# Kernel tuning notes

Hardware: AMD Instinct MI355X
Metric: run time of the kernel (lower is better)

## Reference

```python
import math
import jax
import jax.numpy as jnp
from jax import lax
import numpy as np

D_MODEL = 1024
BATCH = 4
SEQ = 8192
DEPTH = 2

HEAD_DIM = 64
EPS = 1e-6
NEG_INF = -1e30
GRID_W = 64
A_HEADS = 8
A_KV_HEADS = 2
A_GROUP = A_HEADS // A_KV_HEADS
Q_BLOCK = 128
ROPE_THETA = 10000.0
B_GROUPS = 3
B_HEADS_PER_GROUP = 4
B_HEADS = B_GROUPS * B_HEADS_PER_GROUP
B_WINDOWS = (128, 512, 2048)
B_DILATIONS = (1, 4, 16)
N_BUCKETS = 32
MAX_DISTANCE = 1024
C_HEADS = 8
C_HEAD_DIM = 64
C_INNER = C_HEADS * C_HEAD_DIM
C_GROUPS = 2
C_STATE = 128
C_CONV = 5
C_CHUNK = 128
A_Q = A_HEADS * HEAD_DIM
A_KV = A_KV_HEADS * HEAD_DIM
A_OUT = A_Q
B_QKV = B_HEADS * HEAD_DIM
B_OUT = B_HEADS_PER_GROUP * HEAD_DIM
C_BC = C_GROUPS * C_STATE
C_XBC = C_INNER + 2 * C_BC
N_BRANCH = 3
SPLIT_WIDTHS = (A_Q, A_KV, A_KV, A_OUT,
                B_QKV, B_QKV, B_QKV, B_OUT,
                C_INNER, C_INNER, C_BC, C_BC, C_HEADS, C_HEADS,
                N_BRANCH * D_MODEL)
D_IN_PROJ = sum(SPLIT_WIDTHS)
SPLIT_POINTS = tuple(int(v) for v in np.cumsum(SPLIT_WIDTHS)[:-1])


def rms_norm(x, w):
    xf = x.astype(jnp.float32)
    y = xf * lax.rsqrt(jnp.mean(xf * xf, axis=-1, keepdims=True) + EPS)
    return y.astype(x.dtype) * w.astype(x.dtype)


def axial_rope(x, row_idx, col_idx):
    half = x.shape[-1] // 2
    quarter = half // 2
    freqs = ROPE_THETA ** (-jnp.arange(quarter, dtype=jnp.float32) / quarter)

    def rotate(seg, pos):
        ang = pos.astype(jnp.float32)[:, None] * freqs
        cos = jnp.cos(ang)[:, None, :].astype(seg.dtype)
        sin = jnp.sin(ang)[:, None, :].astype(seg.dtype)
        a, b = seg[..., :quarter], seg[..., quarter:]
        return jnp.concatenate([a * cos - b * sin, b * cos + a * sin], axis=-1)

    return jnp.concatenate([rotate(x[..., :half], row_idx), rotate(x[..., half:], col_idx)], axis=-1)


def t5_bucket(rel):
    nb = N_BUCKETS // 2
    max_exact = nb // 2
    ret = jnp.where(rel > 0, nb, 0)
    n = jnp.abs(rel)
    nf = jnp.maximum(n, 1).astype(jnp.float32)
    large = max_exact + (jnp.log(nf / max_exact) / math.log(MAX_DISTANCE / max_exact)
                         * (nb - max_exact)).astype(jnp.int32)
    large = jnp.minimum(large, nb - 1)
    return ret + jnp.where(n < max_exact, n, large)


def mixer_a(q, k, v, q_norm, k_norm, row_idx, col_idx):
    Bsz, S, _ = q.shape
    q = axial_rope(rms_norm(q.reshape(Bsz, S, A_HEADS, HEAD_DIM), q_norm), row_idx, col_idx)
    k = axial_rope(rms_norm(k.reshape(Bsz, S, A_KV_HEADS, HEAD_DIM), k_norm), row_idx, col_idx)
    v = v.reshape(Bsz, S, A_KV_HEADS, HEAD_DIM)
    n_qb = S // Q_BLOCK
    qb = q.reshape(Bsz, n_qb, Q_BLOCK, A_KV_HEADS, A_GROUP, HEAD_DIM).transpose(1, 0, 3, 4, 2, 5)
    k = k.transpose(0, 2, 1, 3)
    v = v.transpose(0, 2, 1, 3)
    scale = HEAD_DIM ** -0.5

    def block(qblk):
        s = jnp.einsum('bkgqe,bkse->bkgqs', qblk, k, preferred_element_type=jnp.float32) * scale
        p = jax.nn.softmax(s, axis=-1)
        return jnp.einsum('bkgqs,bkse->bkgqe', p.astype(v.dtype), v)

    o = lax.map(block, qb)
    return o.transpose(1, 0, 4, 2, 3, 5).reshape(Bsz, S, A_OUT)


def dilated_group_attention(q, k, v, bias_table, dilation, side):
    Bsz, S, H, E = q.shape
    M = S // dilation
    nb = -(-M // side)
    Mp = nb * side

    def phases(t):
        return t.reshape(Bsz, M, dilation, H, E).transpose(0, 2, 3, 1, 4)

    qd = jnp.pad(phases(q), ((0, 0), (0, 0), (0, 0), (0, Mp - M), (0, 0)))
    qd = qd.reshape(Bsz, dilation, H, nb, side, E)

    def band(t):
        t = jnp.pad(phases(t), ((0, 0), (0, 0), (0, 0), (side, side + Mp - M), (0, 0)))
        t = t.reshape(Bsz, dilation, H, nb + 2, side, E)
        return jnp.concatenate([t[:, :, :, :-2], t[:, :, :, 1:-1], t[:, :, :, 2:]], axis=4)

    kw, vw = band(k), band(v)
    qi = jnp.arange(side)[:, None]
    kk = jnp.arange(3 * side)[None, :]
    rel = kk - side - qi
    m_k = jnp.arange(nb)[:, None, None] * side + kk[None] - side
    valid = (jnp.abs(rel) <= side)[None] & (m_k >= 0) & (m_k < M)
    bias = bias_table[t5_bucket(rel * dilation)].transpose(2, 0, 1)
    s = jnp.einsum('bdhnqe,bdhnke->bdhnqk', qd, kw, preferred_element_type=jnp.float32) * (E ** -0.5)
    s = s + bias[None, None, :, None].astype(jnp.float32)
    s = jnp.where(valid, s, NEG_INF)
    mx = jnp.max(s, axis=-1, keepdims=True)
    e = jnp.exp(s - mx)
    den = jnp.sum(e, axis=-1, keepdims=True)
    p = e / den
    lse = (mx + jnp.log(den))[..., 0]
    o = jnp.einsum('bdhnqk,bdhnke->bdhnqe', p.astype(v.dtype), vw)
    o = o.reshape(Bsz, dilation, H, Mp, E)[:, :, :, :M].transpose(0, 3, 1, 2, 4).reshape(Bsz, S, H, E)
    lse = lse.reshape(Bsz, dilation, H, Mp)[..., :M].transpose(0, 3, 1, 2).reshape(Bsz, S, H)
    return o, lse


def mixer_b(q, k, v, q_norm, k_norm, rel_bias):
    Bsz, S, _ = q.shape
    shp = (Bsz, S, B_GROUPS, B_HEADS_PER_GROUP, HEAD_DIM)
    q = rms_norm(q.reshape(shp), q_norm)
    k = rms_norm(k.reshape(shp), k_norm)
    v = v.reshape(shp)
    outs, lses = [], []
    for g in range(B_GROUPS):
        d = B_DILATIONS[g]
        side = B_WINDOWS[g] // (2 * d)
        tbl = rel_bias[:, g * B_HEADS_PER_GROUP:(g + 1) * B_HEADS_PER_GROUP]
        o, l = dilated_group_attention(q[:, :, g], k[:, :, g], v[:, :, g], tbl, d, side)
        outs.append(o)
        lses.append(l)
    w = jax.nn.softmax(jnp.stack(lses, axis=0), axis=0)
    o = jnp.sum(w[..., None].astype(outs[0].dtype) * jnp.stack(outs, axis=0), axis=0)
    return o.reshape(Bsz, S, B_OUT)


def segsum(x):
    T = x.shape[-1]
    xr = jnp.broadcast_to(x[..., None], x.shape + (T,))
    strict = jnp.tril(jnp.ones((T, T), dtype=bool), -1)
    cs = jnp.cumsum(jnp.where(strict, xr, 0.0), axis=-2)
    return jnp.where(jnp.tril(jnp.ones((T, T), dtype=bool)), cs, -jnp.inf)


def ssd_chunked(xdt, a, Bm, Cm):
    b, l, h, p = xdt.shape
    n = Bm.shape[-1]
    c = l // C_CHUNK
    x = xdt.astype(jnp.float32).reshape(b, c, C_CHUNK, h, p)
    Bc = Bm.astype(jnp.float32).reshape(b, c, C_CHUNK, h, n)
    Cc = Cm.astype(jnp.float32).reshape(b, c, C_CHUNK, h, n)
    A = a.astype(jnp.float32).reshape(b, c, C_CHUNK, h).transpose(0, 3, 1, 2)
    A_cs = jnp.cumsum(A, axis=-1)
    Lm = jnp.exp(segsum(A))
    CB = jnp.einsum('bclhn,bcshn->bhcls', Cc, Bc)
    y_diag = jnp.einsum('bhcls,bcshp->bclhp', CB * Lm, x)
    decay_states = jnp.exp(A_cs[..., -1:] - A_cs)
    states = jnp.einsum('bclhn,bhcl,bclhp->bchpn', Bc, decay_states, x)
    states = jnp.concatenate([jnp.zeros_like(states[:, :1]), states], axis=1)
    decay_chunk = jnp.exp(segsum(jnp.pad(A_cs[..., -1], ((0, 0), (0, 0), (1, 0)))))
    states = jnp.einsum('bhzc,bchpn->bzhpn', decay_chunk, states)[:, :-1]
    y_off = jnp.einsum('bclhn,bchpn,bhcl->bclhp', Cc, states, jnp.exp(A_cs))
    return (y_diag + y_off).reshape(b, l, h, p)


def mixer_c(xc, zc, bc, cc, dtf, dtb, conv_w, conv_b, a_log, dt_bias, d_skip, norm_w):
    Bsz, S, _ = xc.shape
    xbc = jnp.concatenate([xc, bc, cc], axis=-1)
    xbc = lax.conv_general_dilated(xbc, conv_w[:, None, :].astype(xbc.dtype), (1,),
                                   [(C_CONV // 2, C_CONV // 2)],
                                   dimension_numbers=('NWC', 'WIO', 'NWC'),
                                   feature_group_count=C_XBC)
    xbc = jax.nn.silu(xbc + conv_b.astype(xbc.dtype))
    xs, Bm, Cm = jnp.split(xbc, [C_INNER, C_INNER + C_BC], axis=-1)
    xs = xs.reshape(Bsz, S, C_HEADS, C_HEAD_DIM)
    rep = C_HEADS // C_GROUPS
    Bm = jnp.repeat(Bm.reshape(Bsz, S, C_GROUPS, C_STATE), rep, axis=2)
    Cm = jnp.repeat(Cm.reshape(Bsz, S, C_GROUPS, C_STATE), rep, axis=2)
    A = -jnp.exp(a_log.astype(jnp.float32))
    dt_f = jax.nn.softplus(dtf.astype(jnp.float32) + dt_bias[0].astype(jnp.float32))
    dt_b = jax.nn.softplus(dtb.astype(jnp.float32) + dt_bias[1].astype(jnp.float32))
    y_f = ssd_chunked(xs * dt_f[..., None], dt_f * A[0], Bm, Cm)
    flip = lambda t: jnp.flip(t, axis=1)
    y_b = flip(ssd_chunked(flip(xs * dt_b[..., None]), flip(dt_b * A[1]), flip(Bm), flip(Cm)))
    y = y_f + y_b + d_skip.astype(jnp.float32)[:, None] * xs
    y = y.reshape(Bsz, S, C_INNER).astype(xc.dtype)
    return rms_norm(y * jax.nn.silu(zc), norm_w)


def setup_inputs(seed: int = 0) -> dict:
    key = jax.random.key(seed)
    ks = jax.random.split(key, 24)
    f32 = jnp.float32

    def nrm(k, shape, s):
        return jax.random.normal(k, shape, f32) * s

    x = nrm(ks[0], (BATCH, SEQ, D_MODEL), 1.0)
    c = nrm(ks[1], (BATCH, D_MODEL), 1.0)
    norm_w = 1.0 + nrm(ks[2], (DEPTH, D_MODEL), 0.1)
    w_ada = nrm(ks[3], (DEPTH, D_MODEL, 3 * D_MODEL), 0.5 * D_MODEL ** -0.5)
    b_ada = nrm(ks[4], (DEPTH, 3 * D_MODEL), 0.02)
    w_in = nrm(ks[5], (DEPTH, D_MODEL, D_IN_PROJ), D_MODEL ** -0.5)
    b_gate = nrm(ks[6], (DEPTH, N_BRANCH * D_MODEL), 0.1)
    q_norm_a = 1.0 + nrm(ks[7], (DEPTH, HEAD_DIM), 0.1)
    k_norm_a = 1.0 + nrm(ks[8], (DEPTH, HEAD_DIM), 0.1)
    q_norm_b = 1.0 + nrm(ks[9], (DEPTH, HEAD_DIM), 0.1)
    k_norm_b = 1.0 + nrm(ks[10], (DEPTH, HEAD_DIM), 0.1)
    rel_bias = nrm(ks[11], (N_BUCKETS, B_HEADS), 0.5)
    conv_w = nrm(ks[12], (DEPTH, C_CONV, C_XBC), C_CONV ** -0.5)
    conv_b = nrm(ks[13], (DEPTH, C_XBC), 0.02)
    a_log = jnp.log(jax.random.uniform(ks[14], (DEPTH, 2, C_HEADS), f32, 1.0, 16.0))
    dt0 = jnp.exp(jax.random.uniform(ks[15], (DEPTH, 2, C_HEADS), f32, math.log(1e-3), math.log(1e-1)))
    dt_bias = dt0 + jnp.log(-jnp.expm1(-dt0))
    d_skip = 1.0 + nrm(ks[16], (DEPTH, C_HEADS), 0.1)
    ssm_norm_w = 1.0 + nrm(ks[17], (DEPTH, C_INNER), 0.1)
    w_proj_a = nrm(ks[18], (DEPTH, A_OUT, D_MODEL), A_OUT ** -0.5)
    w_proj_b = nrm(ks[19], (DEPTH, B_OUT, D_MODEL), B_OUT ** -0.5)
    w_proj_c = nrm(ks[20], (DEPTH, C_INNER, D_MODEL), C_INNER ** -0.5)
    w_out = nrm(ks[21], (DEPTH, D_MODEL, D_MODEL), D_MODEL ** -0.5)
    return {"x": x, "c": c, "norm_w": norm_w, "w_ada": w_ada, "b_ada": b_ada,
            "w_in": w_in, "b_gate": b_gate, "q_norm_a": q_norm_a, "k_norm_a": k_norm_a,
            "q_norm_b": q_norm_b, "k_norm_b": k_norm_b, "rel_bias": rel_bias,
            "conv_w": conv_w, "conv_b": conv_b, "a_log": a_log, "dt_bias": dt_bias,
# ... rest of the reference not shown
```

## Files before the change

kernel.hip:

```cpp
#include <hip/hip_runtime.h>
#include <hip/hip_cooperative_groups.h>
#include <cstdint>
#include <cstdio>
namespace cg = cooperative_groups;

typedef unsigned short bf16_t;
typedef short bf16x8 __attribute__((ext_vector_type(8)));
typedef short v4i16 __attribute__((ext_vector_type(4)));
typedef float f32x2 __attribute__((ext_vector_type(2)));
typedef float f32x4 __attribute__((ext_vector_type(4)));
typedef float f32x16 __attribute__((ext_vector_type(16)));
typedef unsigned u32x2 __attribute__((ext_vector_type(2)));
typedef unsigned u32x4 __attribute__((ext_vector_type(4)));
typedef __bf16 bf16x2_t __attribute__((ext_vector_type(2)));
#define LDSAS __attribute__((address_space(3)))
#define VTID ((int)(threadIdx.x & 255u))
__device__ __forceinline__ int vblk_() { int h_ = threadIdx.x >> 8; asm volatile("" : "+v"(h_)); return __builtin_amdgcn_readfirstlane(2 * (int)blockIdx.x + h_); }
#define VBLK vblk_()
#define VGRID ((int)(2u * gridDim.x))
constexpr int HALF_LDS = 73728, LDS_TOTAL = 147456;

constexpr int SEQ = 8192, DM = 1024, NBATCH = 4, NBH = 2, TP = NBH * SEQ, DEPTH = 2;
constexpr int NP = 8704;
constexpr float EPS = 1e-6f;
constexpr float LOG2E = 1.4426950408889634f, LN2 = 0.6931471805599453f;
constexpr int NSEG = 16, SEGLEN = 512, TSUB = 32, NSUB = SEGLEN / TSUB;

constexpr size_t MiB = 1u << 20;
constexpr size_t WS_WIN = 0;
constexpr size_t WS_WPA = 34 * MiB;
constexpr size_t WS_WPB = 36 * MiB;
constexpr size_t WS_WPC = 37 * MiB;
constexpr size_t WS_WOUT = 39 * MiB;
constexpr size_t WS_MOD = 43 * MiB;
constexpr size_t WS_ROPE = 43 * MiB + 128 * 1024;
constexpr size_t WS_BND = 43 * MiB + 160 * 1024;
constexpr size_t WS_RSTD = 43 * MiB + 256 * 1024;
constexpr size_t WS_SEGT = 43 * MiB + 512 * 1024;
constexpr size_t WS_LSE = 44 * MiB;
constexpr size_t WS_DT = 45 * MiB;
constexpr size_t WS_BAR = 46 * MiB;
constexpr size_t WS_H = 48 * MiB;
constexpr size_t WS_QA = 80 * MiB;
constexpr size_t WS_KA = 96 * MiB;
constexpr size_t WS_VA = 100 * MiB;
constexpr size_t WS_GA = 104 * MiB;
constexpr size_t WS_QB = 120 * MiB;
constexpr size_t WS_KB = 144 * MiB;
constexpr size_t WS_VB = 168 * MiB;
constexpr size_t WS_GB = 192 * MiB;
constexpr size_t WS_XBC = 200 * MiB;
constexpr size_t WS_ZS = 232 * MiB;
constexpr size_t WS_MG = 248 * MiB;
constexpr size_t WS_YF = 344 * MiB;
constexpr size_t WS_YS = 360 * MiB;
constexpr size_t WS_YBM = 376 * MiB;
constexpr size_t WS_YC = 384 * MiB;
constexpr size_t WS_MRG = 400 * MiB;
constexpr size_t WS_ST = 432 * MiB;

struct Params {
    const float *x, *c, *norm_w, *w_ada, *b_ada, *w_in, *b_gate, *q_norm_a, *k_norm_a, *q_norm_b, *k_norm_b, *rel_bias,
        *conv_w, *conv_b, *a_log, *dt_bias, *d_skip, *ssm_norm_w, *w_proj_a, *w_proj_b, *w_proj_c, *w_out;
    float* out;
    unsigned char* ws;
};


#define AS1 __attribute__((address_space(1)))
#define GLOBF(f) do { AS1 const float* g_ = (AS1 const float*)p.f; asm volatile("" : "+s"(g_)); q.f = (const float*)g_; } while (0)
__device__ __forceinline__ Params launder(const Params& p) {
    Params q;
    GLOBF(x); GLOBF(c); GLOBF(norm_w); GLOBF(w_ada); GLOBF(b_ada); GLOBF(w_in); GLOBF(b_gate); GLOBF(q_norm_a); GLOBF(k_norm_a); GLOBF(q_norm_b); GLOBF(k_norm_b); GLOBF(rel_bias);
    GLOBF(conv_w); GLOBF(conv_b); GLOBF(a_log); GLOBF(dt_bias); GLOBF(d_skip); GLOBF(ssm_norm_w); GLOBF(w_proj_a); GLOBF(w_proj_b); GLOBF(w_proj_c); GLOBF(w_out);
    { AS1 float* g_ = (AS1 float*)p.out; asm volatile("" : "+s"(g_)); q.out = (float*)g_; }
    { AS1 unsigned char* g_ = (AS1 unsigned char*)p.ws; asm volatile("" : "+s"(g_)); q.ws = (unsigned char*)g_; }
    return q;
}
__device__ __forceinline__ unsigned pk2(float lo, float hi) { f32x2 v = {lo, hi}; bf16x2_t b = __builtin_convertvector(v, bf16x2_t); return __builtin_bit_cast(unsigned, b); }
__device__ __forceinline__ float bf2f(unsigned short b) { return __uint_as_float(((unsigned)b) << 16); }
__device__ __forceinline__ float bflo(unsigned u) { return __uint_as_float(u << 16); }
__device__ __forceinline__ float bfhi(unsigned u) { return __uint_as_float(u & 0xffff0000u); }
__device__ __forceinline__ float siluf(float v) { return v * __builtin_amdgcn_rcpf(1.f + __builtin_amdgcn_exp2f(-1.4426950408889634f * v)); }
__device__ __forceinline__ float sigmf(float v) { return __builtin_amdgcn_rcpf(1.f + __builtin_amdgcn_exp2f(-1.4426950408889634f * v)); }
__device__ __forceinline__ float wave_sum(float v) {
#pragma unroll
    for (int o = 1; o < 64; o <<= 1) v += __shfl_xor(v, o);
    return v;
}
__device__ __forceinline__ v4i16 tr16(const unsigned char* p) { return __builtin_amdgcn_ds_read_tr16_b64_v4i16((LDSAS v4i16*)p); }
__device__ __forceinline__ bf16x8 cat8(v4i16 a, v4i16 b) { return (bf16x8){a[0], a[1], a[2], a[3], b[0], b[1], b[2], b[3]}; }
__device__ __forceinline__ int crow(int r, int hi) { return (r & 3) + 8 * (r >> 2) + 4 * hi; }

__device__ __forceinline__ void p0_transpose(const float* __restrict__ W, int ldw, int K, bf16_t* __restrict__ Wt, int k0, int n0, int mode,
                                             const float* __restrict__ rowscale, float* tile) {
    const int tid = VTID, tx = tid & 63, ty = tid >> 6;
    const int np = n0 + tx; int n = np; bool valid = true;
    if (mode == 1) {
        if (np < 4352) n = np; else if (np < 4864) n = np + 512; else if (np < 5376) n = np - 512;
        else if (np < 8448) n = np + 16; else if (np < 8464) n = np - 3072; else { valid = false; n = 0; }
    }
#pragma unroll 4
    for (int i = 0; i < 16; ++i) {
        const int k = ty + 4 * i; float v = valid ? W[(size_t)(k0 + k) * ldw + n] : 0.f;
        if (rowscale) v *= rowscale[k0 + k];
        tile[k * 65 + tx] = v;
    }
    __syncthreads();
    const int r = tid >> 2, kc = (tid & 3) * 16;
    u32x4 o0, o1;
    o0.x = pk2(tile[(kc + 0) * 65 + r], tile[(kc + 1) * 65 + r]); o0.y = pk2(tile[(kc + 2) * 65 + r], tile[(kc + 3) * 65 + r]);
    o0.z = pk2(tile[(kc + 4) * 65 + r], tile[(kc + 5) * 65 + r]); o0.w = pk2(tile[(kc + 6) * 65 + r], tile[(kc + 7) * 65 + r]);
    o1.x = pk2(tile[(kc + 8) * 65 + r], tile[(kc + 9) * 65 + r]); o1.y = pk2(tile[(kc + 10) * 65 + r], tile[(kc + 11) * 65 + r]);
    o1.z = pk2(tile[(kc + 12) * 65 + r], tile[(kc + 13) * 65 + r]); o1.w = pk2(tile[(kc + 14) * 65 + r], tile[(kc + 15) * 65 + r]);
    bf16_t* dst = Wt + (size_t)(n0 + r) * K + k0 + kc;
    *(u32x4*)dst = o0; *(u32x4*)(dst + 8) = o1;
    __syncthreads();
}

__device__ void phase0(const Params& p, unsigned char* smem) {
    const int tid = VTID;
    float* tile = (float*)smem;
    constexpr int I_IN = 16 * 136, I_PA = 8 * 16, I_PB = 4 * 16, I_PC = 8 * 16, I_OUT = 16 * 16, I_L = I_IN + I_PA + I_PB + I_PC + I_OUT;
    constexpr int I_T = 2 * I_L, I_MOD = 192, I_ALL = I_T + I_MOD + 1;
    for (int item = VBLK; item < I_ALL; item += VGRID) {
        if (item < I_T) {
            const int l = item / I_L; int r = item % I_L;
            if (r < I_IN) { const int kt = r / 136, nt = r % 136;
                p0_transpose(p.w_in + (size_t)l * 1024 * 8464, 8464, 1024, (bf16_t*)(p.ws + WS_WIN) + (size_t)l * NP * 1024, kt * 64, nt * 64, 1, nullptr, tile); continue; }
            r -= I_IN;
            if (r < I_PA) { const int kt = r / 16, nt = r % 16;
                p0_transpose(p.w_proj_a + (size_t)l * 512 * 1024, 1024, 512, (bf16_t*)(p.ws + WS_WPA) + (size_t)l * 1024 * 512, kt * 64, nt * 64, 0, nullptr, tile); continue; }
            r -= I_PA;
            if (r < I_PB) { const int kt = r / 16, nt = r % 16;
                p0_transpose(p.w_proj_b + (size_t)l * 256 * 1024, 1024, 256, (bf16_t*)(p.ws + WS_WPB) + (size_t)l * 1024 * 256, kt * 64, nt * 64, 0, nullptr, tile); continue; }
            r -= I_PB;
            if (r < I_PC) { const int kt = r / 16, nt = r % 16;
                p0_transpose(p.w_proj_c + (size_t)l * 512 * 1024, 1024, 512, (bf16_t*)(p.ws + WS_WPC) + (size_t)l * 1024 * 512, kt * 64, nt * 64, 0, p.ssm_norm_w + l * 512, tile); continue; }
            r -= I_PC;
            { const int kt = r / 16, nt = r % 16;
                p0_transpose(p.w_out + (size_t)l * 1024 * 1024, 1024, 1024, (bf16_t*)(p.ws + WS_WOUT) + (size_t)l * 1024 * 1024, kt * 64, nt * 64, 0, nullptr, tile); }
        } else if (item < I_T + I_MOD) {
// ... 385 lines not shown
    }
#undef ATA_LOAD
#undef ATA_STORE
#undef ATA_COMPUTE
    lacc += __shfl_xor(lacc, 32);
    if (hi == 0) lq[r32] = lacc;
    asm volatile("s_waitcnt lgkmcnt(0)" ::: "memory");
#pragma unroll
    for (int rr = 0; rr < 16; ++rr) {
        const int q = crow(rr, hi); const float inv = 1.f / lq[q];
        const size_t off = (tokq + q) * 512 + hq * 64 + r32;
        const float g0 = bf2f(GA[off]), g1 = bf2f(GA[off + 32]);
        QA[off] = (bf16_t)(pk2(o0[rr] * inv * g0, 0.f) & 0xffffu);
        QA[off + 32] = (bf16_t)(pk2(o1[rr] * inv * g1, 0.f) & 0xffffu);
    }
}

__device__ void attn_b_item(const Params& p, int item, int l, unsigned char* smem) {
    int tid_ = VTID; asm volatile("" : "+v"(tid_));
    const int tid = tid_, lane = tid & 63, w = tid >> 6, r32 = lane & 31, hi = lane >> 5;
    const int blk = item & 63, j = (item >> 6) & 3, bg = item >> 8, g = bg % 3, b = bg / 3;
    const int sh = 2 * g, dil = 1 << sh, Mlen = SEQ >> sh;
    bf16_t* Ks = (bf16_t*)(smem + AT_KS); unsigned char* Vs = smem + AT_VS; float* lq = (float*)(smem + AT_LQ) + w * 32; float* lut = (float*)(smem + AT_LUT);
    bf16_t* QB = (bf16_t*)(p.ws + WS_QB) + (size_t)bg * SEQ * 256 + j * 64;
    const bf16_t* KB = (const bf16_t*)(p.ws + WS_KB) + (size_t)bg * SEQ * 256 + j * 64;
    const bf16_t* VB = (const bf16_t*)(p.ws + WS_VB) + (size_t)bg * SEQ * 256 + j * 64;
    float* LSE = (float*)(p.ws + WS_LSE) + (size_t)bg * SEQ * 4 + j;
    const int p0r = blk * 128, seq_lo = (p0r / Mlen) * Mlen, seq_hi = seq_lo + Mlen;
    __syncthreads();
    if (tid < 129) {
        const int rel = tid - 64, n = (rel < 0 ? -rel : rel) * dil;
        int bk;
        if (n < 8) bk = n; else { bk = 8 + (n >= 15) + (n >= 27) + (n >= 50) + (n >= 91) + (n >= 166) + (n >= 305) + (n >= 559); }
        if (rel > 0) bk += 16;
        lut[tid] = p.rel_bias[bk * 12 + g * 4 + j] * LOG2E;
    }
    const int qpos = p0r + w * 32 + r32;
    bf16x8 qr[4];
#pragma unroll
    for (int ds = 0; ds < 4; ++ds) qr[ds] = *(const bf16x8*)(QB + (size_t)qpos * 256 + ds * 16 + hi * 8);
    const float nshift = -((const float*)(p.ws + WS_BND))[2 + l];
    f32x16 o0, o1;
#pragma unroll
    for (int i = 0; i < 16; ++i) { o0[i] = 0.f; o1[i] = 0.f; }
    float lacc = 0.f;
    u32x4 rk[2], rv[2];
    for (int kt = 0; kt < 4; ++kt) {
        const int kbase = p0r - 64 + 64 * kt;
#pragma unroll
        for (int i = 0; i < 2; ++i) { const int c = tid + 256 * i, row = c >> 3, ch = c & 7;
            int pr = kbase + row; pr = pr < 0 ? 0 : (pr > SEQ - 1 ? SEQ - 1 : pr);
            rk[i] = *(const u32x4*)(KB + (size_t)pr * 256 + ch * 8); rv[i] = *(const u32x4*)(VB + (size_t)pr * 256 + ch * 8); }
        __syncthreads();
        AT_STAGE_STORE();
        __syncthreads();
        f32x16 p0, p1;
#pragma unroll
        for (int i = 0; i < 16; ++i) { p0[i] = nshift; p1[i] = nshift; }
        at_qk(p0, p1, Ks, qr, r32, hi);
#pragma unroll
        for (int i = 0; i < 16; ++i) {
            const int kv0 = kbase + crow(i, hi), kv1 = kv0 + 32;
            const int rel0 = kv0 - qpos, rel1 = kv1 - qpos;
            const bool ok0 = rel0 >= -64 && rel0 <= 64 && kv0 >= seq_lo && kv0 < seq_hi;
            const bool ok1 = rel1 >= -64 && rel1 <= 64 && kv1 >= seq_lo && kv1 < seq_hi;
            const float e0 = __builtin_amdgcn_exp2f(p0[i] + lut[ok0 ? rel0 + 64 : 64]);
            const float e1 = __builtin_amdgcn_exp2f(p1[i] + lut[ok1 ? rel1 + 64 : 64]);
            p0[i] = ok0 ? e0 : 0.f; p1[i] = ok1 ? e1 : 0.f; lacc += p0[i] + p1[i];
        }
        at_pv(o0, o1, p0, p1, Vs, lane);
    }
    lacc += __shfl_xor(lacc, 32);
    if (hi == 0) { lq[r32] = lacc; LSE[(size_t)qpos * 4] = (-nshift + log2f(lacc)) * LN2; }
    asm volatile("s_waitcnt lgkmcnt(0)" ::: "memory");
#pragma unroll
    for (int rr = 0; rr < 16; ++rr) {
        const int q = crow(rr, hi); const float inv = 1.f / lq[q];
        const size_t off = (size_t)(p0r + w * 32 + q) * 256 + r32;
        QB[off] = (bf16_t)(pk2(o0[rr] * inv, 0.f) & 0xffffu);
        QB[off + 32] = (bf16_t)(pk2(o1[rr] * inv, 0.f) & 0xffffu);
    }
}

constexpr int SS_BS = 0, SS_CS = 8704, SS_XS = 17408, SS_XWS = 22016, SS_GS = 26624, SS_SB = 29184, SS_CW = 46592, SS_SC = 54272, SS_DTA = 55296, SS_END = 57344;

template <int PASS>
__device__ void ssd_item(const Params& p, int item, int l, unsigned char* smem) {
    int tid_ = VTID; asm volatile("" : "+v"(tid_));
    const int tid = tid_, lane = tid & 63, w = tid >> 6, idx = lane & 15, kq = lane >> 4;
    const int seg = item & 15, h = (item >> 4) & 7, dir = (item >> 7) & 1, b = item >> 8, grp = h >> 2;
    bf16_t* Bs = (bf16_t*)(smem + SS_BS); bf16_t* Cs = (bf16_t*)(smem + SS_CS); bf16_t* Xs = (bf16_t*)(smem + SS_XS); bf16_t* Xws = (bf16_t*)(smem + SS_XWS);
    bf16_t* Gs = (bf16_t*)(smem + SS_GS); bf16_t* Sb = (bf16_t*)(smem + SS_SB); float* cwl = (float*)(smem + SS_CW); float* sc = (float*)(smem + SS_SC);
    float* s_dt = sc, *s_c = sc + 32, *s_rs = sc + 64, *s_wl = sc + 96, *s_tot = sc + 128;
    const bf16_t* XBC = (const bf16_t*)(p.ws + WS_XBC);
    const float* DT = (const float*)(p.ws + WS_DT);
    float* ST = (float*)(p.ws + WS_ST); float* SEGT = (float*)(p.ws + WS_SEGT);
    bf16_t* Y = (bf16_t*)(p.ws + (dir ? WS_YS : WS_YF));
    const float Aneg = -__expf(p.a_log[l * 16 + dir * 8 + h]);
    const float Dh = p.d_skip[l * 8 + h];
    __syncthreads();
    for (int e = tid; e < 6 * 320; e += 256) {
        const int tap = e / 320, lc = e % 320;
        const int ch = lc < 64 ? h * 64 + lc : (lc < 192 ? 512 + grp * 128 + (lc - 64) : 768 + grp * 128 + (lc - 192));
        cwl[e] = tap < 5 ? p.conv_w[(size_t)l * 5 * 1024 + tap * 1024 + ch] : p.conv_b[l * 1024 + ch];
    }
    f32x4 S[8];
#pragma unroll
    for (int nt = 0; nt < 8; ++nt) S[nt] = (f32x4){0.f, 0.f, 0.f, 0.f};
    const int ibase = item & ~15;
    if (PASS == 3) {
        if (dir == 0) {
            for (int e = 0; e < seg; ++e) { const float dc = __expf(SEGT[ibase + e]); const f32x4* src = (const f32x4*)(ST + (size_t)(ibase + e) * 8192);
#pragma unroll
                for (int nt = 0; nt < 8; ++nt) S[nt] = S[nt] * dc + src[(w * 8 + nt) * 64 + lane]; }
        } else {
            for (int e = NSEG - 1; e > seg; --e) { const float dc = __expf(SEGT[ibase + e]); const f32x4* src = (const f32x4*)(ST + (size_t)(ibase + e) * 8192);
#pragma unroll
                for (int nt = 0; nt < 8; ++nt) S[nt] = S[nt] * dc + src[(w * 8 + nt) * 64 + lane]; }
        }
#pragma unroll
        for (int nt = 0; nt < 8; ++nt) st4bf(Sb + (16 * w + idx) * 136 + 16 * nt + 4 * kq, S[nt]);
    }
    float* s_dta = (float*)(smem + SS_DTA);
    for (int e = tid; e < SEGLEN; e += 256) s_dta[e] = DT[((size_t)b * SEQ + seg * SEGLEN + e) * 16 + dir * 8 + h];
    float segtot = 0.f;
    const int ci0 = tid % 40, tg0 = tid / 40, ci1 = (tid + 64) % 40, tg1 = (tid + 64) / 40;
    const int sc0 = ci0 < 8 ? h * 64 + ci0 * 8 : (ci0 < 24 ? 512 + grp * 128 + (ci0 * 8 - 64) : 768 + grp * 128 + (ci0 * 8 - 192));
    const int sc1 = ci1 < 8 ? h * 64 + ci1 * 8 : (ci1 < 24 ? 512 + grp * 128 + (ci1 * 8 - 64) : 768 + grp * 128 + (ci1 * 8 - 192));
    const bool has1 = tid >= 192;
#define SS_CONV(RAW, CI, TG) do { const int lc_ = (CI) * 8; float ac_[4][8]; \
        { const f32x4 a_ = *(const f32x4*)(cwl + 5 * 320 + lc_), b_ = *(const f32x4*)(cwl + 5 * 320 + lc_ + 4); \
          _Pragma("unroll") for (int l_ = 0; l_ < 4; ++l_) { ac_[l_][0] = a_.x; ac_[l_][1] = a_.y; ac_[l_][2] = a_.z; ac_[l_][3] = a_.w; ac_[l_][4] = b_.x; ac_[l_][5] = b_.y; ac_[l_][6] = b_.z; ac_[l_][7] = b_.w; } } \
        _Pragma("unroll") for (int k_ = 0; k_ < 5; ++k_) { const f32x4 wa_ = *(const f32x4*)(cwl + k_ * 320 + lc_), wb_ = *(const f32x4*)(cwl + k_ * 320 + lc_ + 4); \
            _Pragma("unroll") for (int l_ = 0; l_ < 4; ++l_) { const u32x4 v_ = RAW[l_ + k_]; \
                ac_[l_][0] += bflo(v_.x) * wa_.x; ac_[l_][1] += bfhi(v_.x) * wa_.y; ac_[l_][2] += bflo(v_.y) * wa_.z; ac_[l_][3] += bfhi(v_.y) * wa_.w; \
                ac_[l_][4] += bflo(v_.z) * wb_.x; ac_[l_][5] += bfhi(v_.z) * wb_.y; ac_[l_][6] += bflo(v_.w) * wb_.z; ac_[l_][7] += bfhi(v_.w) * wb_.w; } \
            asm volatile("" ::: "memory"); } \
        _Pragma("unroll") for (int l_ = 0; l_ < 4; ++l_) { const int lrow_ = 4 * (TG) + l_; float* a_ = ac_[l_]; \
            _Pragma("unroll") for (int e_ = 0; e_ < 8; ++e_) a_[e_] = siluf(a_[e_]); \
            u32x4 o_; o_.x = pk2(a_[0], a_[1]); o_.y = pk2(a_[2], a_[3]); o_.z = pk2(a_[4], a_[5]); o_.w = pk2(a_[6], a_[7]); \
            if ((CI) < 8) { *(u32x4*)(Xs + lrow_ * 72 + lc_) = o_; const float wl_ = s_wl[lrow_]; \
                u32x4 o2_; o2_.x = pk2(a_[0] * wl_, a_[1] * wl_); o2_.y = pk2(a_[2] * wl_, a_[3] * wl_); o2_.z = pk2(a_[4] * wl_, a_[5] * wl_); o2_.w = pk2(a_[6] * wl_, a_[7] * wl_); \
                *(u32x4*)(Xws + lrow_ * 72 + lc_) = o2_; } \
            else if ((CI) < 24) *(u32x4*)(Bs + lrow_ * 136 + (lc_ - 64)) = o_; \
            else *(u32x4*)(Cs + lrow_ * 136 + (lc_ - 192)) = o_; } } while (0)
    const size_t tokb = (size_t)b * SEQ;
    const unsigned char* xb_ = (const unsigned char*)(XBC + tokb * 1024);
    u32x4 raw0[8];
#define SS_LOAD0(T0) do { const unsigned o0_ = (unsigned)((((T0) + 4 * tg0 - 2) * 1024 + sc0) * 2); \
        _Pragma("unroll") for (int r_ = 0; r_ < 8; ++r_) { const int tt0 = (T0) + 4 * tg0 - 2 + r_; raw0[r_] = (u32x4){0u, 0u, 0u, 0u}; \
            if (tt0 >= 0 && tt0 < SEQ) raw0[r_] = *(const u32x4*)(xb_ + (o0_ + (unsigned)(r_ * 2048))); } } while (0)
    for (int si = 0; si < NSUB; ++si) {
        const int scn = dir ? (NSUB - 1 - si) : si;
        const int t0 = seg * SEGLEN + scn * TSUB;
        __syncthreads();
        SS_LOAD0(t0);
        if (w == 0) {
            float dtv = 0.f, av = 0.f;
            if (lane < 32) { dtv = s_dta[scn * TSUB + lane]; av = dtv * Aneg; }
            float pre = av;
#pragma unroll
            for (int o = 1; o < 32; o <<= 1) { const float t = __shfl_up(pre, o); if (lane >= o) pre += t; }
            const float tot = __shfl(pre, 31);
            const float cc = dir ? (tot - pre + av) : pre;
            if (lane < 32) { s_dt[lane] = dtv; s_c[lane] = cc; s_rs[lane] = __expf(cc); s_wl[lane] = dtv * __expf(tot - cc); }
            if (lane == 0) s_tot[0] = tot;
        }
        __syncthreads();
        segtot += s_tot[0];
        SS_CONV(raw0, ci0, tg0);
        if (has1) {
            const unsigned o1_ = (unsigned)(((t0 + 4 * tg1 - 2) * 1024 + sc1) * 2);
#pragma unroll
            for (int r_ = 0; r_ < 8; ++r_) {
                const int tt1 = t0 + 4 * tg1 - 2 + r_;
                raw0[r_] = (u32x4){0u, 0u, 0u, 0u};
                if (tt1 >= 0 && tt1 < SEQ) raw0[r_] = *(const u32x4*)(xb_ + (o1_ + (unsigned)(r_ * 2048)));
            }
            SS_CONV(raw0, ci1, tg1);
        }
        __syncthreads();
        if (PASS == 3) {
            const int it = w >> 1, jt = w & 1;
            f32x4 cb = (f32x4){0.f, 0.f, 0.f, 0.f};
#pragma unroll
            for (int ks = 0; ks < 4; ++ks) {
                const bf16x8 fb = *(const bf16x8*)(Bs + (16 * jt + idx) * 136 + ks * 32 + kq * 8);
                const bf16x8 fc = *(const bf16x8*)(Cs + (16 * it + idx) * 136 + ks * 32 + kq * 8);
                cb = __builtin_amdgcn_mfma_f32_16x16x32_bf16(fb, fc, cb, 0, 0, 0);
            }
            {
                const int ii = 16 * it + idx; const float ci_ = s_c[ii];
                f32x4 gv;
#pragma unroll
                for (int rg = 0; rg < 4; ++rg) {
                    const int jj = 16 * jt + 4 * kq + rg;
                    const bool ok = dir ? (jj >= ii) : (jj <= ii);
                    const float e = __expf(ci_ - s_c[jj]) * s_dt[jj];
                    gv[rg] = ok ? cb[rg] * e : 0.f;
                }
                st4bf(Gs + ii * 40 + 16 * jt + 4 * kq, gv);
            }
            __syncthreads();
            const unsigned char* xtr = (const unsigned char*)Xs + (8 * kq + (idx >> 2)) * 144 + (16 * w + 4 * (idx & 3)) * 2;
            const bf16x8 xf = cat8(tr16(xtr), tr16(xtr + 4 * 144));
#pragma unroll 1
            for (int it2 = 0; it2 < 2; ++it2) {
                const int ii = 16 * it2 + idx;
                const bf16x8 gf = *(const bf16x8*)(Gs + ii * 40 + 8 * kq);
                f32x4 yd = (f32x4){0.f, 0.f, 0.f, 0.f}, yo = (f32x4){0.f, 0.f, 0.f, 0.f};
                yd = __builtin_amdgcn_mfma_f32_16x16x32_bf16(xf, gf, yd, 0, 0, 0);
#pragma unroll
                for (int ks = 0; ks < 4; ++ks) {
                    const bf16x8 sf = *(const bf16x8*)(Sb + (16 * w + idx) * 136 + ks * 32 + kq * 8);
                    const bf16x8 cf = *(const bf16x8*)(Cs + ii * 136 + ks * 32 + kq * 8);
                    yo = __builtin_amdgcn_mfma_f32_16x16x32_bf16(sf, cf, yo, 0, 0, 0);
                }
                f32x4 y = yd + yo * s_rs[ii];
                if (dir == 0) { const u32x2 xv = *(const u32x2*)(Xs + ii * 72 + 16 * w + 4 * kq);
                    y.x += Dh * bflo(xv.x); y.y += Dh * bfhi(xv.x); y.z += Dh * bflo(xv.y); y.w += Dh * bfhi(xv.y); }
                st4bf(Y + (tokb + t0 + ii) * 512 + h * 64 + 16 * w + 4 * kq, y);
            }
        }
        {
            const float dc = __expf(s_tot[0]);
            const unsigned char* xw = (const unsigned char*)Xws + (8 * kq + (idx >> 2)) * 144 + (16 * w + 4 * (idx & 3)) * 2;
            const bf16x8 xwf = cat8(tr16(xw), tr16(xw + 4 * 144));
            bf16x8 bfv[8];
#pragma unroll
            for (int nt = 0; nt < 8; ++nt) {
                const unsigned char* bt = (const unsigned char*)Bs + (8 * kq + (idx >> 2)) * 272 + (16 * nt + 4 * (idx & 3)) * 2;
                bfv[nt] = cat8(tr16(bt), tr16(bt + 4 * 272));
            }
            __builtin_amdgcn_sched_barrier(0);
#pragma unroll
            for (int nt = 0; nt < 8; ++nt) S[nt] = __builtin_amdgcn_mfma_f32_16x16x32_bf16(bfv[nt], xwf, S[nt] * dc, 0, 0, 0);
            __builtin_amdgcn_sched_barrier(0);
            if (PASS == 3) {
#pragma unroll
                for (int nt = 0; nt < 8; ++nt) st4bf(Sb + (16 * w + idx) * 136 + 16 * nt + 4 * kq, S[nt]);
            }
        }
    }
    if (PASS == 1) {
        f32x4* dst = (f32x4*)(ST + (size_t)item * 8192);
#pragma unroll
        for (int nt = 0; nt < 8; ++nt) dst[(w * 8 + nt) * 64 + lane] = S[nt];
        if (tid == 0) SEGT[item] = segtot;
    }
}

__device__ void post2_phase(const Params& p) {
    int tx_ = threadIdx.x; asm volatile("" : "+v"(tx_));
    const int lane = tx_ & 63, gw = blockIdx.x * 8 + (tx_ >> 6), nw = gridDim.x * 8;
    const bf16_t* OB = (const bf16_t*)(p.ws + WS_QB); const float* LSE = (const float*)(p.ws + WS_LSE);
    const bf16_t* GB = (const bf16_t*)(p.ws + WS_GB);
    bf16_t* YBM = (bf16_t*)(p.ws + WS_YBM);
    const bf16_t* YF = (const bf16_t*)(p.ws + WS_YF); const bf16_t* YS = (const bf16_t*)(p.ws + WS_YS); const bf16_t* ZS = (const bf16_t*)(p.ws + WS_ZS);
    bf16_t* YC = (bf16_t*)(p.ws + WS_YC); float* RS = (float*)(p.ws + WS_RSTD);
    for (int row = gw; row < TP; row += nw) {
        const int bl = row >> 13, tt = row & (SEQ - 1), j = lane >> 4;
        float ls[3]; size_t ro[3];
#pragma unroll
        for (int g = 0; g < 3; ++g) { const int sh = 2 * g; const int pp = (tt & ((1 << sh) - 1)) * (SEQ >> sh) + (tt >> sh);
            ro[g] = (size_t)(bl * 3 + g) * SEQ + pp; ls[g] = LSE[ro[g] * 4 + j]; }
        const float mx = fmaxf(ls[0], fmaxf(ls[1], ls[2]));
        float wg[3]; float ws = 0.f;
#pragma unroll
        for (int g = 0; g < 3; ++g) { wg[g] = __expf(ls[g] - mx); ws += wg[g]; }
        const float inv = 1.f / ws;
        f32x4 acc = (f32x4){0.f, 0.f, 0.f, 0.f};
#pragma unroll
        for (int g = 0; g < 3; ++g) { const u32x2 v = *(const u32x2*)(OB + ro[g] * 256 + 4 * lane); const float wv = wg[g] * inv;
            acc.x += wv * bflo(v.x); acc.y += wv * bfhi(v.x); acc.z += wv * bflo(v.y); acc.w += wv * bfhi(v.y); }
        { const u32x2 gt = *(const u32x2*)(GB + (size_t)row * 256 + 4 * lane);
          acc.x *= bflo(gt.x); acc.y *= bfhi(gt.x); acc.z *= bflo(gt.y); acc.w *= bfhi(gt.y); }
        st4bf(YBM + (size_t)row * 256 + 4 * lane, acc);
        const u32x4 a = *(const u32x4*)(YF + (size_t)row * 512 + 8 * lane), bq = *(const u32x4*)(YS + (size_t)row * 512 + 8 * lane), z = *(const u32x4*)(ZS + (size_t)row * 512 + 8 * lane);
        float y[8];
        y[0] = (bflo(a.x) + bflo(bq.x)) * bflo(z.x); y[1] = (bfhi(a.x) + bfhi(bq.x)) * bfhi(z.x);
        y[2] = (bflo(a.y) + bflo(bq.y)) * bflo(z.y); y[3] = (bfhi(a.y) + bfhi(bq.y)) * bfhi(z.y);
        y[4] = (bflo(a.z) + bflo(bq.z)) * bflo(z.z); y[5] = (bfhi(a.z) + bfhi(bq.z)) * bfhi(z.z);
        y[6] = (bflo(a.w) + bflo(bq.w)) * bflo(z.w); y[7] = (bfhi(a.w) + bfhi(bq.w)) * bfhi(z.w);
        float ss = 0.f;
#pragma unroll
        for (int e = 0; e < 8; ++e) ss += y[e] * y[e];
        ss = wave_sum(ss);
        u32x4 o; o.x = pk2(y[0], y[1]); o.y = pk2(y[2], y[3]); o.z = pk2(y[4], y[5]); o.w = pk2(y[6], y[7]);
        *(u32x4*)(YC + (size_t)row * 512 + 8 * lane) = o;
        if (lane == 0) RS[row] = rsqrtf(ss * (1.f / 512.f) + EPS);
    }
}


#define XB_TMO      128
#define XB_XCNT(j)  (256  + 64 * (j))
#define XB_XSUB(j)  (1280 + 64 * (j))
#define XB_XGEN(j)  (2304 + 64 * (j))
#define XB_TOP      3328
#define XB_TOPGEN   3392
#define XCD_BAR_WORDS 3456
#define XB_SPIN_CAP (1u << 20)
__device__ __forceinline__ unsigned xb_ld(unsigned* p)              { return __hip_atomic_load(p, __ATOMIC_RELAXED, __HIP_MEMORY_SCOPE_AGENT); }
__device__ __forceinline__ unsigned xb_add(unsigned* p, unsigned v) { return __hip_atomic_fetch_add(p, v, __ATOMIC_RELAXED, __HIP_MEMORY_SCOPE_AGENT); }
__device__ __forceinline__ unsigned xb_xcc_id() { return (unsigned)__builtin_amdgcn_s_getreg((3 << 11) | 20) & 0xFu; }
#define XB_SPIN(cond, bar) do { unsigned _sp = 0; while (cond) { __builtin_amdgcn_s_sleep(1); \
    if ((++_sp & 255u) == 0u) { if (xb_ld(&(bar)[XB_TMO])) break; if (_sp > XB_SPIN_CAP) { atomicAdd(&(bar)[XB_TMO], 1u); break; } } } } while (0)
struct XcdBarrier { unsigned* bar; unsigned x; volatile LDSAS unsigned* st; };
__device__ __forceinline__ XcdBarrier xcd_barrier_post(unsigned* bar, volatile LDSAS unsigned* st) {
    XcdBarrier b; b.bar = bar; b.x = xb_xcc_id(); b.st = st;
    if (threadIdx.x == 0) (void)xb_add(&bar[XB_XCNT(b.x)], 1u);
    return b;
}
__device__ __forceinline__ void xcd_barrier_complete(unsigned* bar, unsigned x, unsigned& nloc, unsigned& nx) {
    const unsigned G = gridDim.x * gridDim.y * gridDim.z;
    unsigned sum, cnt, mine, sp = 0u;
    for (;;) {
        sum = 0u; cnt = 0u; mine = 0u;
#pragma unroll
        for (unsigned j = 0; j < 16; ++j) { const unsigned c = xb_ld(&bar[XB_XCNT(j)]); sum += c; cnt += (c > 0u) ? 1u : 0u; mine = (j == x) ? c : mine; }
        if (sum == G) break;
        __builtin_amdgcn_s_sleep(1);
        if ((++sp & 255u) == 0u) { if (xb_ld(&bar[XB_TMO])) break; if (sp > XB_SPIN_CAP) { atomicAdd(&bar[XB_TMO], 1u); break; } }
    }
    nloc = mine > 0u ? mine : 1u; nx = cnt > 0u ? cnt : 1u;
}
__device__ __forceinline__ void xcd_barrier(const XcdBarrier& b) {
    asm volatile("s_waitcnt vmcnt(0)" ::: "memory");
    __syncthreads();
    if (threadIdx.x == 0) {
        unsigned* bar = b.bar;
        __builtin_amdgcn_s_waitcnt(0);
        unsigned nloc = b.st[0], nx = b.st[1];
        if (nloc == 0u) { xcd_barrier_complete(bar, b.x, nloc, nx); b.st[0] = nloc; b.st[1] = nx; }
        const unsigned old = xb_add(&bar[XB_XSUB(b.x)], 1u);
        const unsigned gen = old / nloc;
        if (old + 1u == (gen + 1u) * nloc) {
            __builtin_amdgcn_fence(__ATOMIC_RELEASE, "agent");
            asm volatile("s_waitcnt vmcnt(0)" ::: "memory");
            const unsigned og = xb_add(&bar[XB_TOP], 1u);
            const unsigned tg = og / nx;
            if (og + 1u == (tg + 1u) * nx) xb_add(&bar[XB_TOPGEN], 1u);
            else XB_SPIN(xb_ld(&bar[XB_TOPGEN]) == tg, bar);
            __builtin_amdgcn_fence(__ATOMIC_ACQUIRE, "agent");
            xb_add(&bar[XB_XGEN(b.x)], 1u);
            asm volatile("s_waitcnt vmcnt(0)" ::: "memory");
        } else {
            XB_SPIN(xb_ld(&bar[XB_XGEN(b.x)]) == gen, bar);
            __builtin_amdgcn_fence(__ATOMIC_ACQUIRE, "agent");
            asm volatile("s_waitcnt vmcnt(0)" ::: "memory");
        }
    }
    __syncthreads();
}

__device__ __forceinline__ unsigned char* lds_half(unsigned char* smem) { int h_ = threadIdx.x >> 8; asm volatile("" : "+v"(h_)); return smem + h_ * HALF_LDS; }
__global__ void __launch_bounds__(512, 2) hybrid_fwd(Params p) {
    cg::grid_group grid = cg::this_grid();
    extern __shared__ __attribute__((aligned(16))) unsigned char smem[];
    volatile LDSAS unsigned* bst = (volatile LDSAS unsigned*)(smem + LDS_TOTAL - 16);
    if (threadIdx.x < 4) bst[threadIdx.x] = 0u;
    __syncthreads();
    const XcdBarrier xbar = xcd_barrier_post((unsigned*)(p.ws + WS_BAR), bst);
    { const Params q = launder(p); phase0(q, lds_half(smem)); }
    grid.sync();
#pragma unroll 1
    for (int l = 0; l < DEPTH; ++l) {
#pragma unroll 1
        for (int hb = 0; hb < 2; ++hb) {
            { const Params q = launder(p); norm_phase(q, l, hb, (l == 0) ? q.x : q.out); }
            xcd_barrier(xbar);
            { const Params q = launder(p); gemm1_phase(q, l, hb, smem); }
            xcd_barrier(xbar);
            { const Params q = launder(p); unsigned char* smh = lds_half(smem);
#pragma unroll 1
              for (int it = VBLK; it < 512 + 1536; it += VGRID) { if (it < 512) ssd_item<1>(q, it, l, smh); else attn_b_item(q, it - 512, l, smh); } }
            xcd_barrier(xbar);
            { const Params q = launder(p); unsigned char* smh = lds_half(smem);
#pragma unroll 1
              for (int it = VBLK; it < 1024 + 512; it += VGRID) { if (it < 1024) attn_a_item(q, it, l, smh); else ssd_item<3>(q, it - 1024, l, smh); } }
            xcd_barrier(xbar);
            { const Params q = launder(p); post2_phase(q); }
            xcd_barrier(xbar);
            { const Params q = launder(p); merge_phase(q, l, smem); }
            xcd_barrier(xbar);
            { const Params q = launder(p); out_phase(q, l, hb, (l == 0) ? q.x : q.out, smem); }
        }
    }
}

extern "C" void kernel_launch(void* const* d_in, const int* in_sizes, int n_in, void* d_out, int out_size, void* d_ws, size_t ws_size, hipStream_t stream) {
    static int grid_blocks = 0;
    if (!grid_blocks) {
        int dev = 0, cus = 0, per_cu = 0;
        hipGetDevice(&dev);
        hipDeviceGetAttribute(&cus, hipDeviceAttributeMultiprocessorCount, dev);
        hipFuncSetAttribute((const void*)hybrid_fwd, hipFuncAttributeMaxDynamicSharedMemorySize, LDS_TOTAL);
        hipOccupancyMaxActiveBlocksPerMultiprocessor(&per_cu, hybrid_fwd, 512, LDS_TOTAL);
        if (per_cu > 1) per_cu = 1;
        if (per_cu < 1) per_cu = 1;
        grid_blocks = cus * per_cu;
    }
    Params p{};
    const float** pp = (const float**)&p;
    for (int i = 0; i < 22; ++i) pp[i] = (const float*)d_in[i];
    p.out = (float*)d_out; p.ws = (unsigned char*)d_ws;
    hipMemsetAsync((unsigned char*)d_ws + WS_BAR, 0, XCD_BAR_WORDS * 4, stream);
    void* args[] = {&p};
    hipError_t e = hipLaunchCooperativeKernel((void*)hybrid_fwd, dim3(grid_blocks), dim3(512), args, LDS_TOTAL, stream);
    if (e != hipSuccess) fprintf(stderr, "cooperative launch failed: %s (grid %d)\n", hipGetErrorString(e), grid_blocks);
}
```

Measured before the change: 5.073 ms.

## Hoist SSD depthwise conv into a separate grid phase writing a conv buffer

```diff
diff --git a/kernel.hip b/kernel.hip
--- a/kernel.hip
+++ b/kernel.hip
@@ -58,6 +58,7 @@
 constexpr size_t WS_YC = 384 * MiB;
 constexpr size_t WS_MRG = 400 * MiB;
 constexpr size_t WS_ST = 432 * MiB;
+constexpr size_t WS_XBCC = 448 * MiB;
 
 struct Params {
     const float *x, *c, *norm_w, *w_ada, *b_ada, *w_in, *b_gate, *q_norm_a, *k_norm_a, *q_norm_b, *k_norm_b, *rel_bias,
@@ -609,6 +610,35 @@
     }
 }
 
+__device__ void conv_phase(const Params& p, int l) {
+    int tx_ = threadIdx.x; asm volatile("" : "+v"(tx_));
+    const bf16_t* XBC = (const bf16_t*)(p.ws + WS_XBC);
+    bf16_t* XC = (bf16_t*)(p.ws + WS_XBCC);
+    const float* cw = p.conv_w + (size_t)l * 5 * 1024; const float* cb = p.conv_b + l * 1024;
+    const int nthr = gridDim.x * 512;
+    for (int u = blockIdx.x * 512 + tx_; u < (TP / 4) * 128; u += nthr) {
+        const int ch = (u & 127) * 8, tg = u >> 7, tok0 = tg * 4, tt0 = tok0 & (SEQ - 1);
+        u32x4 raw[8];
+#pragma unroll
+        for (int r = 0; r < 8; ++r) { const int tt = tt0 - 2 + r; raw[r] = (u32x4){0u, 0u, 0u, 0u};
+            if (tt >= 0 && tt < SEQ) raw[r] = *(const u32x4*)(XBC + (size_t)(tok0 - 2 + r) * 1024 + ch); }
+        float ac[4][8];
+        { const f32x4 a = *(const f32x4*)(cb + ch), b2 = *(const f32x4*)(cb + ch + 4);
+#pragma unroll
+          for (int t = 0; t < 4; ++t) { ac[t][0] = a.x; ac[t][1] = a.y; ac[t][2] = a.z; ac[t][3] = a.w; ac[t][4] = b2.x; ac[t][5] = b2.y; ac[t][6] = b2.z; ac[t][7] = b2.w; } }
+#pragma unroll
+        for (int k = 0; k < 5; ++k) { const f32x4 wa = *(const f32x4*)(cw + k * 1024 + ch), wb = *(const f32x4*)(cw + k * 1024 + ch + 4);
+#pragma unroll
+            for (int t = 0; t < 4; ++t) { const u32x4 v = raw[t + k];
+                ac[t][0] += bflo(v.x) * wa.x; ac[t][1] += bfhi(v.x) * wa.y; ac[t][2] += bflo(v.y) * wa.z; ac[t][3] += bfhi(v.y) * wa.w;
+                ac[t][4] += bflo(v.z) * wb.x; ac[t][5] += bfhi(v.z) * wb.y; ac[t][6] += bflo(v.w) * wb.z; ac[t][7] += bfhi(v.w) * wb.w; } }
+#pragma unroll
+        for (int t = 0; t < 4; ++t) { u32x4 o;
+            o.x = pk2(siluf(ac[t][0]), siluf(ac[t][1])); o.y = pk2(siluf(ac[t][2]), siluf(ac[t][3])); o.z = pk2(siluf(ac[t][4]), siluf(ac[t][5])); o.w = pk2(siluf(ac[t][6]), siluf(ac[t][7]));
+            *(u32x4*)(XC + (size_t)(tok0 + t) * 1024 + ch) = o; }
+    }
+}
+
 constexpr int SS_BS = 0, SS_CS = 8704, SS_XS = 17408, SS_XWS = 22016, SS_GS = 26624, SS_SB = 29184, SS_CW = 46592, SS_SC = 54272, SS_DTA = 55296, SS_END = 57344;
 
 template <int PASS>
@@ -626,11 +656,6 @@
     const float Aneg = -__expf(p.a_log[l * 16 + dir * 8 + h]);
     const float Dh = p.d_skip[l * 8 + h];
     __syncthreads();
-    for (int e = tid; e < 6 * 320; e += 256) {
-        const int tap = e / 320, lc = e % 320;
-        const int ch = lc < 64 ? h * 64 + lc : (lc < 192 ? 512 + grp * 128 + (lc - 64) : 768 + grp * 128 + (lc - 192));
-        cwl[e] = tap < 5 ? p.conv_w[(size_t)l * 5 * 1024 + tap * 1024 + ch] : p.conv_b[l * 1024 + ch];
-    }
     f32x4 S[8];
 #pragma unroll
     for (int nt = 0; nt < 8; ++nt) S[nt] = (f32x4){0.f, 0.f, 0.f, 0.f};
@@ -651,37 +676,20 @@
     float* s_dta = (float*)(smem + SS_DTA);
     for (int e = tid; e < SEGLEN; e += 256) s_dta[e] = DT[((size_t)b * SEQ + seg * SEGLEN + e) * 16 + dir * 8 + h];
     float segtot = 0.f;
-    const int ci0 = tid % 40, tg0 = tid / 40, ci1 = (tid + 64) % 40, tg1 = (tid + 64) / 40;
-    const int sc0 = ci0 < 8 ? h * 64 + ci0 * 8 : (ci0 < 24 ? 512 + grp * 128 + (ci0 * 8 - 64) : 768 + grp * 128 + (ci0 * 8 - 192));
-    const int sc1 = ci1 < 8 ? h * 64 + ci1 * 8 : (ci1 < 24 ? 512 + grp * 128 + (ci1 * 8 - 64) : 768 + grp * 128 + (ci1 * 8 - 192));
-    const bool has1 = tid >= 192;
-#define SS_CONV(RAW, CI, TG) do { const int lc_ = (CI) * 8; float ac_[4][8]; \
-        { const f32x4 a_ = *(const f32x4*)(cwl + 5 * 320 + lc_), b_ = *(const f32x4*)(cwl + 5 * 320 + lc_ + 4); \
-          _Pragma("unroll") for (int l_ = 0; l_ < 4; ++l_) { ac_[l_][0] = a_.x; ac_[l_][1] = a_.y; ac_[l_][2] = a_.z; ac_[l_][3] = a_.w; ac_[l_][4] = b_.x; ac_[l_][5] = b_.y; ac_[l_][6] = b_.z; ac_[l_][7] = b_.w; } } \
-        _Pragma("unroll") for (int k_ = 0; k_ < 5; ++k_) { const f32x4 wa_ = *(const f32x4*)(cwl + k_ * 320 + lc_), wb_ = *(const f32x4*)(cwl + k_ * 320 + lc_ + 4); \
-            _Pragma("unroll") for (int l_ = 0; l_ < 4; ++l_) { const u32x4 v_ = RAW[l_ + k_]; \
-                ac_[l_][0] += bflo(v_.x) * wa_.x; ac_[l_][1] += bfhi(v_.x) * wa_.y; ac_[l_][2] += bflo(v_.y) * wa_.z; ac_[l_][3] += bfhi(v_.y) * wa_.w; \
-                ac_[l_][4] += bflo(v_.z) * wb_.x; ac_[l_][5] += bfhi(v_.z) * wb_.y; ac_[l_][6] += bflo(v_.w) * wb_.z; ac_[l_][7] += bfhi(v_.w) * wb_.w; } \
-            asm volatile("" ::: "memory"); } \
-        _Pragma("unroll") for (int l_ = 0; l_ < 4; ++l_) { const int lrow_ = 4 * (TG) + l_; float* a_ = ac_[l_]; \
-            _Pragma("unroll") for (int e_ = 0; e_ < 8; ++e_) a_[e_] = siluf(a_[e_]); \
-            u32x4 o_; o_.x = pk2(a_[0], a_[1]); o_.y = pk2(a_[2], a_[3]); o_.z = pk2(a_[4], a_[5]); o_.w = pk2(a_[6], a_[7]); \
-            if ((CI) < 8) { *(u32x4*)(Xs + lrow_ * 72 + lc_) = o_; const float wl_ = s_wl[lrow_]; \
-                u32x4 o2_; o2_.x = pk2(a_[0] * wl_, a_[1] * wl_); o2_.y = pk2(a_[2] * wl_, a_[3] * wl_); o2_.z = pk2(a_[4] * wl_, a_[5] * wl_); o2_.w = pk2(a_[6] * wl_, a_[7] * wl_); \
-                *(u32x4*)(Xws + lrow_ * 72 + lc_) = o2_; } \
-            else if ((CI) < 24) *(u32x4*)(Bs + lrow_ * 136 + (lc_ - 64)) = o_; \
-            else *(u32x4*)(Cs + lrow_ * 136 + (lc_ - 192)) = o_; } } while (0)
     const size_t tokb = (size_t)b * SEQ;
-    const unsigned char* xb_ = (const unsigned char*)(XBC + tokb * 1024);
-    u32x4 raw0[8];
-#define SS_LOAD0(T0) do { const unsigned o0_ = (unsigned)((((T0) + 4 * tg0 - 2) * 1024 + sc0) * 2); \
-        _Pragma("unroll") for (int r_ = 0; r_ < 8; ++r_) { const int tt0 = (T0) + 4 * tg0 - 2 + r_; raw0[r_] = (u32x4){0u, 0u, 0u, 0u}; \
-            if (tt0 >= 0 && tt0 < SEQ) raw0[r_] = *(const u32x4*)(xb_ + (o0_ + (unsigned)(r_ * 2048))); } } while (0)
+    const unsigned char* xb_ = (const unsigned char*)((const bf16_t*)(p.ws + WS_XBCC) + tokb * 1024);
+    unsigned soff[5];
+#pragma unroll
+    for (int i = 0; i < 5; ++i) { const int u = tid + 256 * i, lrow = u / 40, ci = u % 40;
+        const int scol = ci < 8 ? h * 64 + ci * 8 : (ci < 24 ? 512 + grp * 128 + (ci * 8 - 64) : 768 + grp * 128 + (ci * 8 - 192));
+        soff[i] = (unsigned)((lrow * 1024 + scol) * 2); }
     for (int si = 0; si < NSUB; ++si) {
         const int scn = dir ? (NSUB - 1 - si) : si;
         const int t0 = seg * SEGLEN + scn * TSUB;
         __syncthreads();
-        SS_LOAD0(t0);
+        u32x4 raw[5];
+#pragma unroll
+        for (int i = 0; i < 5; ++i) raw[i] = *(const u32x4*)(xb_ + ((unsigned)(t0 * 2048) + soff[i]));
         if (w == 0) {
             float dtv = 0.f, av = 0.f;
             if (lane < 32) { dtv = s_dta[scn * TSUB + lane]; av = dtv * Aneg; }
@@ -695,26 +703,25 @@
         }
         __syncthreads();
         segtot += s_tot[0];
-        SS_CONV(raw0, ci0, tg0);
-        if (has1) {
-            const unsigned o1_ = (unsigned)(((t0 + 4 * tg1 - 2) * 1024 + sc1) * 2);
-#pragma unroll
-            for (int r_ = 0; r_ < 8; ++r_) {
-                const int tt1 = t0 + 4 * tg1 - 2 + r_;
-                raw0[r_] = (u32x4){0u, 0u, 0u, 0u};
-                if (tt1 >= 0 && tt1 < SEQ) raw0[r_] = *(const u32x4*)(xb_ + (o1_ + (unsigned)(r_ * 2048)));
-            }
-            SS_CONV(raw0, ci1, tg1);
-        }
+#pragma unroll
+        for (int i = 0; i < 5; ++i) { const int u = tid + 256 * i, lrow = u / 40, ci = u % 40, lc = ci * 8; const u32x4 o = raw[i];
+            if (ci < 8) { *(u32x4*)(Xs + lrow * 72 + lc) = o; const float wl = s_wl[lrow];
+                u32x4 o2; o2.x = pk2(bflo(o.x) * wl, bfhi(o.x) * wl); o2.y = pk2(bflo(o.y) * wl, bfhi(o.y) * wl); o2.z = pk2(bflo(o.z) * wl, bfhi(o.z) * wl); o2.w = pk2(bflo(o.w) * wl, bfhi(o.w) * wl);
+                *(u32x4*)(Xws + lrow * 72 + lc) = o2; }
+            else if (ci < 24) *(u32x4*)(Bs + lrow * 136 + (lc - 64)) = o;
+            else *(u32x4*)(Cs + lrow * 136 + (lc - 192)) = o; }
         __syncthreads();
         if (PASS == 3) {
             const int it = w >> 1, jt = w & 1;
             f32x4 cb = (f32x4){0.f, 0.f, 0.f, 0.f};
-#pragma unroll
-            for (int ks = 0; ks < 4; ++ks) {
-                const bf16x8 fb = *(const bf16x8*)(Bs + (16 * jt + idx) * 136 + ks * 32 + kq * 8);
-                const bf16x8 fc = *(const bf16x8*)(Cs + (16 * it + idx) * 136 + ks * 32 + kq * 8);
-                cb = __builtin_amdgcn_mfma_f32_16x16x32_bf16(fb, fc, cb, 0, 0, 0);
+            {
+                bf16x8 fb[4], fc[4];
+#pragma unroll
+                for (int ks = 0; ks < 4; ++ks) { fb[ks] = *(const bf16x8*)(Bs + (16 * jt + idx) * 136 + ks * 32 + kq * 8); fc[ks] = *(const bf16x8*)(Cs + (16 * it + idx) * 136 + ks * 32 + kq * 8); }
+                __builtin_amdgcn_sched_barrier(0);
+#pragma unroll
+                for (int ks = 0; ks < 4; ++ks) cb = __builtin_amdgcn_mfma_f32_16x16x32_bf16(fb[ks], fc[ks], cb, 0, 0, 0);
+                __builtin_amdgcn_sched_barrier(0);
             }
             {
                 const int ii = 16 * it + idx; const float ci_ = s_c[ii];
@@ -736,13 +743,14 @@
                 const int ii = 16 * it2 + idx;
                 const bf16x8 gf = *(const bf16x8*)(Gs + ii * 40 + 8 * kq);
                 f32x4 yd = (f32x4){0.f, 0.f, 0.f, 0.f}, yo = (f32x4){0.f, 0.f, 0.f, 0.f};
+                bf16x8 sf[4], cf[4];
+#pragma unroll
+                for (int ks = 0; ks < 4; ++ks) { sf[ks] = *(const bf16x8*)(Sb + (16 * w + idx) * 136 + ks * 32 + kq * 8); cf[ks] = *(const bf16x8*)(Cs + ii * 136 + ks * 32 + kq * 8); }
+                __builtin_amdgcn_sched_barrier(0);
                 yd = __builtin_amdgcn_mfma_f32_16x16x32_bf16(xf, gf, yd, 0, 0, 0);
 #pragma unroll
-                for (int ks = 0; ks < 4; ++ks) {
-                    const bf16x8 sf = *(const bf16x8*)(Sb + (16 * w + idx) * 136 + ks * 32 + kq * 8);
-                    const bf16x8 cf = *(const bf16x8*)(Cs + ii * 136 + ks * 32 + kq * 8);
-                    yo = __builtin_amdgcn_mfma_f32_16x16x32_bf16(sf, cf, yo, 0, 0, 0);
-                }
+                for (int ks = 0; ks < 4; ++ks) yo = __builtin_amdgcn_mfma_f32_16x16x32_bf16(sf[ks], cf[ks], yo, 0, 0, 0);
+                __builtin_amdgcn_sched_barrier(0);
                 f32x4 y = yd + yo * s_rs[ii];
                 if (dir == 0) { const u32x2 xv = *(const u32x2*)(Xs + ii * 72 + 16 * w + 4 * kq);
                     y.x += Dh * bflo(xv.x); y.y += Dh * bfhi(xv.x); y.z += Dh * bflo(xv.y); y.w += Dh * bfhi(xv.y); }
@@ -899,6 +907,8 @@
             xcd_barrier(xbar);
             { const Params q = launder(p); gemm1_phase(q, l, hb, smem); }
             xcd_barrier(xbar);
+            { const Params q = launder(p); conv_phase(q, l); }
+            xcd_barrier(xbar);
             { const Params q = launder(p); unsigned char* smh = lds_half(smem);
 #pragma unroll 1
               for (int it = VBLK; it < 512 + 1536; it += VGRID) { if (it < 512) ssd_item<1>(q, it, l, smh); else attn_b_item(q, it - 512, l, smh); } }
```

Measured after the change: 4.730 ms. 6.8% less time.
